# Kernel tuning notes

Hardware: AMD Instinct MI355X
Metric: run time of the kernel (lower is better)

## Reference

```python
"""Hybrid bidirectional encoder trunk: DEPTH post-norm (DeepNorm) layers.

Each layer:  x <- LN(a*x + 0.5*SwiGLU_1(x))                     (macaron half-step FFN)
             x <- LN(a*x + W_out [A | B | C | D](x W_in))          (parallel head groups)
             x <- LN(a*x + 0.5*SwiGLU_2(x))                     (macaron half-step FFN)
with a = (2*DEPTH)^(1/4).  Head groups (4 heads x 64 = 256 output channels each):
  A: windowed GQA (|t-s| <= 128, banded 128-blocks), learned per-head sink logit, ALiBi
  B: multi-head latent attention (low-rank q / kv, decoupled rotary key), dense bidirectional
  C: GQA with per-head RMS-normalised q/k and 2-D axial rotary over the (t//64, t%64) grid
  D: differential attention (softmax1 - lambda*softmax2) with ALiBi and per-head RMSNorm
Input x: (BATCH, SEQ, D_MODEL) float32.  Output: (BATCH, SEQ, D_MODEL).
"""
import math
import jax, jax.numpy as jnp
from jax import lax

D_MODEL = 1024
BATCH = 2
SEQ = 16384
DEPTH = 4

HEAD_DIM = 64
BLK = 128
GRID_W = 64
WIN_HEADS = 4
WIN_KV_HEADS = 2
WINDOW = 128
MLA_HEADS = 4
MLA_Q_RANK = 256
MLA_KV_RANK = 128
MLA_NOPE = 64
MLA_ROPE = 32
MLA_V = 64
AX_HEADS = 4
AX_KV_HEADS = 2
DIFF_HEADS = 4
DIFF_QK = 32
DIFF_V = 64
A_COLS = (WIN_HEADS + 2 * WIN_KV_HEADS) * HEAD_DIM
B_COLS = MLA_Q_RANK + MLA_KV_RANK + MLA_ROPE
C_COLS = (AX_HEADS + 2 * AX_KV_HEADS) * HEAD_DIM
D_COLS = DIFF_HEADS * (4 * DIFF_QK + DIFF_V)
N_IN = A_COLS + B_COLS + C_COLS + D_COLS
D_MIX = WIN_HEADS * HEAD_DIM + MLA_HEADS * MLA_V + AX_HEADS * HEAD_DIM + DIFF_HEADS * DIFF_V
D_FF = 2816
ROPE_BASE = 10000.0
NORM_EPS = 1e-5
NEG_INF = -1e30


def _layer_norm(x, g, b):
    xf = x.astype(jnp.float32)
    mu = jnp.mean(xf, -1, keepdims=True)
    xc = xf - mu
    var = jnp.mean(xc * xc, -1, keepdims=True)
    y = xc * lax.rsqrt(var + NORM_EPS) * g.astype(jnp.float32) + b.astype(jnp.float32)
    return y.astype(x.dtype)


def _rms_norm(x, g):
    xf = x.astype(jnp.float32)
    y = xf * lax.rsqrt(jnp.mean(xf * xf, -1, keepdims=True) + NORM_EPS)
    return (y * g.astype(jnp.float32)).astype(x.dtype)


def _swiglu(h, w_gu, w_down):
    gate, up = jnp.split(h @ w_gu, 2, axis=-1)
    return (jax.nn.silu(gate) * up) @ w_down


def _alibi_slopes(n):
    return 2.0 ** (-8.0 * (jnp.arange(n, dtype=jnp.float32) + 1.0) / n)


def _rope_angles(pos, dim):
    inv = ROPE_BASE ** (-jnp.arange(0, dim, 2, dtype=jnp.float32) / dim)
    ang = pos.astype(jnp.float32)[:, None] * inv[None, :]
    return jnp.cos(ang), jnp.sin(ang)


def _apply_rope(x, cos, sin):
    c = cos[:, None, :]
    s = sin[:, None, :]
    x1, x2 = jnp.split(x.astype(jnp.float32), 2, axis=-1)
    return jnp.concatenate([x1 * c - x2 * s, x1 * s + x2 * c], -1).astype(x.dtype)


def _dense_attention(q, k, v, scale):
    B, S, Hq, Dk = q.shape
    Hkv = k.shape[2]
    G = Hq // Hkv
    nb = S // BLK
    qb = q.reshape(B, nb, BLK, Hkv, G, Dk).transpose(1, 0, 2, 3, 4, 5)

    def block(qi):
        s = jnp.einsum('bqhgd,bkhd->bhgqk', qi, k).astype(jnp.float32) * scale
        p = jax.nn.softmax(s, axis=-1)
        return jnp.einsum('bhgqk,bkhd->bqhgd', p.astype(v.dtype), v)

    o = lax.map(block, qb)
    return o.transpose(1, 0, 2, 3, 4, 5).reshape(B, S, Hq * v.shape[-1])


def _mixer_window(a, sink, slopes):
    B, S, _ = a.shape
    nb = S // BLK
    G = WIN_HEADS // WIN_KV_HEADS
    q, k, v = jnp.split(a, [WIN_HEADS * HEAD_DIM, (WIN_HEADS + WIN_KV_HEADS) * HEAD_DIM], axis=-1)
    qb = q.reshape(B, nb, BLK, WIN_KV_HEADS, G, HEAD_DIM)

    def band(t):
        tp = jnp.pad(t.reshape(B, S, WIN_KV_HEADS, HEAD_DIM), ((0, 0), (BLK, BLK), (0, 0), (0, 0)))
        tp = tp.reshape(B, nb + 2, BLK, WIN_KV_HEADS, HEAD_DIM)
        return jnp.concatenate([tp[:, :-2], tp[:, 1:-1], tp[:, 2:]], axis=2)

    kw = band(k)
    vw = band(v)
    s = jnp.einsum('bnqhgd,bnkhd->bnhgqk', qb, kw).astype(jnp.float32) * (HEAD_DIM ** -0.5)
    dist = jnp.abs(jnp.arange(BLK)[:, None] - jnp.arange(3 * BLK)[None, :] + BLK)
    kpos = jnp.arange(nb)[:, None] * BLK - BLK + jnp.arange(3 * BLK)[None, :]
    allowed = (dist <= WINDOW)[None] & ((kpos >= 0) & (kpos < S))[:, None, :]
    bias = -slopes.reshape(WIN_KV_HEADS, G, 1, 1) * dist.astype(jnp.float32)
    s = jnp.where(allowed[None, :, None, None], s + bias, NEG_INF)
    sink_logit = jnp.broadcast_to(sink.astype(jnp.float32).reshape(1, 1, WIN_KV_HEADS, G, 1, 1),
                                  s.shape[:-1] + (1,))
    p = jax.nn.softmax(jnp.concatenate([s, sink_logit], axis=-1), axis=-1)[..., :-1]
    o = jnp.einsum('bnhgqk,bnkhd->bnqhgd', p.astype(vw.dtype), vw)
    return o.reshape(B, S, WIN_HEADS * HEAD_DIM)


def _mixer_mla(b, q_norm_g, w_uq, kv_norm_g, w_ukv, pos):
    B, S, _ = b.shape
    c_q, c_kv, k_rope = jnp.split(b, [MLA_Q_RANK, MLA_Q_RANK + MLA_KV_RANK], axis=-1)
    q = (_rms_norm(c_q, q_norm_g) @ w_uq).reshape(B, S, MLA_HEADS, MLA_NOPE + MLA_ROPE)
    kv = (_rms_norm(c_kv, kv_norm_g) @ w_ukv).reshape(B, S, MLA_HEADS, MLA_NOPE + MLA_V)
    cos, sin = _rope_angles(pos, MLA_ROPE)
    q = jnp.concatenate([q[..., :MLA_NOPE], _apply_rope(q[..., MLA_NOPE:], cos, sin)], axis=-1)
    k_r = _apply_rope(k_rope[:, :, None, :], cos, sin)
    k = jnp.concatenate([kv[..., :MLA_NOPE], jnp.broadcast_to(k_r, (B, S, MLA_HEADS, MLA_ROPE))], axis=-1)
    v = kv[..., MLA_NOPE:]
    return _dense_attention(q, k, v, (MLA_NOPE + MLA_ROPE) ** -0.5)


def _mixer_axial(c, q_g, k_g):
    B, S, _ = c.shape
    q, k, v = jnp.split(c, [AX_HEADS * HEAD_DIM, (AX_HEADS + AX_KV_HEADS) * HEAD_DIM], axis=-1)
    q = _rms_norm(q.reshape(B, S, AX_HEADS, HEAD_DIM), q_g)
    k = _rms_norm(k.reshape(B, S, AX_KV_HEADS, HEAD_DIM), k_g)
    v = v.reshape(B, S, AX_KV_HEADS, HEAD_DIM)
    rows = S // GRID_W
    row = jnp.repeat(jnp.arange(rows, dtype=jnp.int32), GRID_W)
    col = jnp.tile(jnp.arange(GRID_W, dtype=jnp.int32), rows)
    half = HEAD_DIM // 2
    cr, sr = _rope_angles(row, half)
    cc, sc = _rope_angles(col, half)

    def axial(t):
        return jnp.concatenate([_apply_rope(t[..., :half], cr, sr), _apply_rope(t[..., half:], cc, sc)], axis=-1)

    return _dense_attention(axial(q), axial(k), v, HEAD_DIM ** -0.5)


def _mixer_diff(d, lam_params, subln_g, slopes, layer_idx):
    B, S, _ = d.shape
    H = DIFF_HEADS
    q, k, v = jnp.split(d, [H * 2 * DIFF_QK, H * 4 * DIFF_QK], axis=-1)
    q = q.reshape(B, S, H, 2, DIFF_QK)
    k = k.reshape(B, S, H, 2, DIFF_QK)
    v = v.reshape(B, S, H, DIFF_V)
    lam_init = 0.8 - 0.6 * math.exp(-0.3 * layer_idx)
    lp = lam_params.astype(jnp.float32)
    lam = jnp.exp(jnp.sum(lp[0] * lp[1])) - jnp.exp(jnp.sum(lp[2] * lp[3])) + lam_init
    nb = S // BLK
    qb = q.reshape(B, nb, BLK, H, 2, DIFF_QK).transpose(1, 0, 2, 3, 4, 5)
    kpos = jnp.arange(S)
    scale = DIFF_QK ** -0.5

    def block(args):
        qi, i = args
        tq = i * BLK + jnp.arange(BLK)
        dist = jnp.abs(tq[:, None] - kpos[None, :]).astype(jnp.float32)
        bias = -slopes[:, None, None] * dist
        s = jnp.einsum('bqhmd,bkhmd->bhmqk', qi, k).astype(jnp.float32) * scale + bias[None, :, None]
        p = jax.nn.softmax(s, axis=-1)
        w = p[:, :, 0] - lam * p[:, :, 1]
        return jnp.einsum('bhqk,bkhd->bqhd', w.astype(v.dtype), v)

    o = lax.map(block, (qb, jnp.arange(nb)))
    o = o.transpose(1, 0, 2, 3, 4).reshape(B, S, H, DIFF_V)
    o = _rms_norm(o, subln_g) * (1.0 - lam_init)
    return o.reshape(B, S, H * DIFF_V)


def _token_mixers(h, w_in, sink, mla_q_norm, mla_w_uq, mla_kv_norm, mla_w_ukv,
                  ax_q_norm, ax_k_norm, diff_lambda, diff_subln, w_out, layer_idx):
    S = h.shape[1]
    proj = h @ w_in
    a, b, c, d = jnp.split(proj, [A_COLS, A_COLS + B_COLS, A_COLS + B_COLS + C_COLS], axis=-1)
    pos = jnp.arange(S, dtype=jnp.int32)
    slopes = _alibi_slopes(WIN_HEADS + DIFF_HEADS)
    o_a = _mixer_window(a, sink, slopes[:WIN_HEADS])
    o_b = _mixer_mla(b, mla_q_norm, mla_w_uq, mla_kv_norm, mla_w_ukv, pos)
    o_c = _mixer_axial(c, ax_q_norm, ax_k_norm)
    o_d = _mixer_diff(d, diff_lambda, diff_subln, slopes[WIN_HEADS:], layer_idx)
    return jnp.concatenate([o_a, o_b, o_c, o_d], axis=-1) @ w_out


def setup_inputs(seed: int = 0) -> dict:
    key = jax.random.key(seed)
    ks = jax.random.split(key, 20)
    f32 = jnp.float32
    beta = (8 * DEPTH) ** -0.25

    def nrm(k, shape, scale):
        return jax.random.normal(k, shape, f32) * scale

    return {
        "x": nrm(ks[0], (BATCH, SEQ, D_MODEL), 1.0),
        "w_in": nrm(ks[1], (DEPTH, D_MODEL, N_IN), D_MODEL ** -0.5),
        "win_sink": nrm(ks[2], (DEPTH, WIN_HEADS), 0.5),
        "mla_q_norm": 1.0 + nrm(ks[3], (DEPTH, MLA_Q_RANK), 0.02),
        "mla_w_uq": nrm(ks[4], (DEPTH, MLA_Q_RANK, MLA_HEADS * (MLA_NOPE + MLA_ROPE)), MLA_Q_RANK ** -0.5),
        "mla_kv_norm": 1.0 + nrm(ks[5], (DEPTH, MLA_KV_RANK), 0.02),
        "mla_w_ukv": nrm(ks[6], (DEPTH, MLA_KV_RANK, MLA_HEADS * (MLA_NOPE + MLA_V)), MLA_KV_RANK ** -0.5),
        "ax_q_norm": 1.0 + nrm(ks[7], (DEPTH, HEAD_DIM), 0.02),
        "ax_k_norm": 1.0 + nrm(ks[8], (DEPTH, HEAD_DIM), 0.02),
        "diff_lambda": nrm(ks[9], (DEPTH, 4, DIFF_QK), 0.1),
        "diff_subln": 1.0 + nrm(ks[10], (DEPTH, DIFF_V), 0.02),
        "w_out": nrm(ks[11], (DEPTH, D_MIX, D_MODEL), beta * D_MIX ** -0.5),
        "ffn_w_gu": nrm(ks[12], (DEPTH, 2, D_MODEL, 2 * D_FF), D_MODEL ** -0.5),
        "ffn_w_down": nrm(ks[13], (DEPTH, 2, D_FF, D_MODEL), beta * D_FF ** -0.5),
        "ln_g": 1.0 + nrm(ks[14], (DEPTH, 3, D_MODEL), 0.02),
        "ln_b": nrm(ks[15], (DEPTH, 3, D_MODEL), 0.02),
    }


def reference(x, w_in, win_sink, mla_q_norm, mla_w_uq, mla_kv_norm, mla_w_ukv,
              ax_q_norm, ax_k_norm, diff_lambda, diff_subln, w_out,
              ffn_w_gu, ffn_w_down, ln_g, ln_b):
    alpha = (2 * DEPTH) ** 0.25
    for l in range(DEPTH):
        x = _layer_norm(alpha * x + 0.5 * _swiglu(x, ffn_w_gu[l, 0], ffn_w_down[l, 0]), ln_g[l, 0], ln_b[l, 0])
        mix = _token_mixers(x, w_in[l], win_sink[l], mla_q_norm[l], mla_w_uq[l], mla_kv_norm[l], mla_w_ukv[l],
                            ax_q_norm[l], ax_k_norm[l], diff_lambda[l], diff_subln[l], w_out[l], l)
        x = _layer_norm(alpha * x + mix, ln_g[l, 1], ln_b[l, 1])
        x = _layer_norm(alpha * x + 0.5 * _swiglu(x, ffn_w_gu[l, 1], ffn_w_down[l, 1]), ln_g[l, 2], ln_b[l, 2])
    return x
```

## Files before the change

### kernel.hip

```cpp
#include <hip/hip_runtime.h>
#include <hip/hip_cooperative_groups.h>
#include <cstdio>
#include <cstdint>
#include <cmath>
namespace cg = cooperative_groups;
namespace pg8 {
#define PG8_LAS __attribute__((address_space(3)))
typedef unsigned short bf16_t;
typedef short bf16x8 __attribute__((ext_vector_type(8)));
typedef float f32x4 __attribute__((ext_vector_type(4)));
typedef unsigned u32x4 __attribute__((ext_vector_type(4)));
constexpr int BM = 256, BK = 64, HALF = 128, HTB = HALF * BK * 2  , STAGE_BYTES = 8 * HTB, NXCD = 8, WGM = 4;

__host__ __device__ __forceinline__ int lds_byte(int r, int c) { const int st = (r >> 4) * 2 + (c >> 5), rr = r & 15, cc = c & 31, ob = rr * 64 + cc * 2; return st * 1024 + (ob ^ (((ob >> 9) & 1) << 5)); }
__host__ __device__ __forceinline__ void stage_rc(int b, int& R, int& C) { const int st = b / 1024, sb = b % 1024, swz = sb ^ (((sb >> 9) & 1) << 5); R = (st >> 1) * 16 + swz / 64; C = (st & 1) * 32 + (swz % 64) / 2; }
__host__ __device__ __forceinline__ int perm32(int rho) { const int n = rho >> 4, i = rho & 15; return 8 * (i >> 2) + 4 * n + (i & 3); }

struct Unit { int pm, pn; };
struct Gemm { const bf16_t* A; const bf16_t* Bt; int M, N, K; };

struct StaticOrder {
    int nM, nN, nwg, G, c;
    __host__ __device__ void init(int M, int N, int G_, int c_) { nM = M / BM; nN = N / BM; nwg = nM * nN; G = G_; c = c_; }
    __host__ __device__ bool next(int i, Unit& u) const {
// ... 215 lines not shown
            const char* a1 = cA + (size_t)(t + 1) * kstep;
            const char* a2 = last ? nA : cA + (size_t)(t + 2) * kstep; const char* b2 = last ? nB : cB + (size_t)(t + 2) * kstep;
            const char* a3 = a2 + kstep; const char* b3 = b2 + kstep;
            if (last && has_next) S.a_ready(nxt);
            if constexpr (SP2) {
            PG8_LDB(B0, 0, 0); PG8_LDB(B1, 0, 1); PG8_SCHED; PG8_LDA(At, 0, 0); PG8_STAGE(PG8_SA(1, 1), a1 + hstep, voffA);
            PG8_WAIT_V(8); PG8_WAIT_L(0); PG8_BAR; PG8_MMA(0, 0, At, B0); PG8_MMA(0, 1, At, B1); PG8_BAR; PG8_SCHED;
            PG8_LDA(At, 0, 1); PG8_STAGE(PG8_SB(0, 0), b2, voffB); PG8_STAGE(PG8_SB(0, 1), b2 + hstep, voffB); PG8_STAGE(PG8_SA(0, 0), a2, voffA);
            PG8_WAIT_V(8); PG8_WAIT_L(0); PG8_BAR; PG8_MMA(1, 0, At, B0); PG8_MMA(1, 1, At, B1); PG8_BAR; PG8_SCHED;
            PG8_LDB(B0, 1, 0); PG8_LDB(B1, 1, 1); PG8_SCHED; PG8_LDA(At, 1, 0); PG8_STAGE(PG8_SA(0, 1), a2 + hstep, voffA);
            PG8_WAIT_V(8); PG8_WAIT_L(0); PG8_BAR; PG8_MMA(0, 0, At, B0); PG8_MMA(0, 1, At, B1); PG8_BAR; PG8_SCHED;
            PG8_LDA(At, 1, 1); PG8_STAGE(PG8_SB(1, 0), b3, voffB); PG8_STAGE(PG8_SB(1, 1), b3 + hstep, voffB); PG8_STAGE(PG8_SA(1, 0), a3, voffA);
            PG8_WAIT_V(8); PG8_WAIT_L(0); PG8_BAR; PG8_MMA(1, 0, At, B0); PG8_MMA(1, 1, At, B1); PG8_BAR; PG8_SCHED;
            } else {
            PG8_LDB(B0, 0, 0); PG8_SCHED; PG8_LDA(At, 0, 0); PG8_STAGE(PG8_SA(1, 1), a1 + hstep, voffA);
            PG8_WAIT_L(8); PG8_BAR; PG8_WAIT_L(0); PG8_MMA(0, 0, At, B0); PG8_BAR; PG8_SCHED;
            PG8_LDB(B1, 0, 1); PG8_STAGE(PG8_SB(0, 0), b2, voffB);
            PG8_BAR; PG8_WAIT_L(0); PG8_MMA(0, 1, At, B1); PG8_BAR;
            PG8_LDA(At, 0, 1); PG8_STAGE(PG8_SA(0, 0), a2, voffA);
            PG8_BAR; PG8_WAIT_L(0); PG8_MMA(1, 0, At, B0); PG8_BAR; PG8_SCHED;
            PG8_STAGE(PG8_SB(0, 1), b2 + hstep, voffB);
            PG8_WAIT_V(6); PG8_BAR; PG8_MMA(1, 1, At, B1); PG8_BAR;
            PG8_LDB(B0, 1, 0); PG8_SCHED; PG8_LDA(At, 1, 0); PG8_STAGE(PG8_SA(0, 1), a2 + hstep, voffA);
            PG8_WAIT_L(8); PG8_BAR; PG8_WAIT_L(0); PG8_MMA(0, 0, At, B0); PG8_BAR; PG8_SCHED;
            PG8_LDB(B1, 1, 1); PG8_STAGE(PG8_SB(1, 0), b3, voffB);
            PG8_BAR; PG8_WAIT_L(0); PG8_MMA(0, 1, At, B1); PG8_BAR;
            PG8_LDA(At, 1, 1); PG8_STAGE(PG8_SA(1, 0), a3, voffA);
            PG8_BAR; PG8_WAIT_L(0); PG8_MMA(1, 0, At, B0); PG8_BAR; PG8_SCHED;
            PG8_STAGE(PG8_SB(1, 1), b3 + hstep, voffB);
            PG8_WAIT_V(6); PG8_BAR; PG8_MMA(1, 1, At, B1); PG8_BAR;
            }
        }
        if constexpr (ALIGN_EPI) { if (wr == 0) PG8_BAR; }
        if constexpr (!Epi::AFTER_DRAIN) { E(acc, cur, wr, wc, fr, fq); S.done(cur); }
        if (!has_next) break;
#pragma unroll
        for (int a = 0; a < 2; ++a)
#pragma unroll
            for (int b = 0; b < 2; ++b)
#pragma unroll
                for (int m = 0; m < 4; ++m)
#pragma unroll
                    for (int n = 0; n < 2; ++n) acc[a][b][m][n] = (f32x4){0.f, 0.f, 0.f, 0.f};
        cur = nxt; cA = nA; cB = nB; ++ui;
        if constexpr (ALIGN_EPI) { if (wr == 1) PG8_BAR; }
    }
    PG8_WAIT_V(0);
    if constexpr (!ALIGN_EPI) { if (wr == 0) PG8_BAR; }
    PG8_BAR;
    if constexpr (Epi::AFTER_DRAIN) { E.fused(acc, cur, wr, wc, fr, fq, lds, wid, lane); S.done(cur); }
#undef PG8_SA
#undef PG8_SB
#undef PG8_STAGE
#undef PG8_LDA
#undef PG8_LDB
#undef PG8_MMA
#undef PG8_WAIT_V
#undef PG8_WAIT_L
#undef PG8_BAR
#undef PG8_SCHED
}
}
#define LAS __attribute__((address_space(3)))
typedef unsigned short bf16_t;
typedef short bf16x8 __attribute__((ext_vector_type(8)));
typedef short s16x4 __attribute__((ext_vector_type(4)));
typedef float f32x4 __attribute__((ext_vector_type(4)));
typedef float f32x16 __attribute__((ext_vector_type(16)));
typedef unsigned u32x4 __attribute__((ext_vector_type(4)));
typedef unsigned u32x2 __attribute__((ext_vector_type(2)));
typedef float f32x2_t __attribute__((ext_vector_type(2)));
typedef __bf16 bf16x2_t __attribute__((ext_vector_type(2)));

constexpr int NB = 2, SEQ = 16384, T = NB * SEQ, DM = 1024, DEPTH = 4, DFF = 2816, NGU = 2 * DFF;
constexpr int NIN_SRC = 2208, NPROJ = 3328;
constexpr int PA = 0, PC = 512, PD = 1024, PCQ = 1792, PCKV = 2048, PKR = 2176, PQUP = 2208, PKVUP = 2592, PEND = 3104;
constexpr float LOG2E = 1.4426950408889634f;
constexpr float NORM_EPS = 1e-5f;
constexpr int NWAVES = 8, NTHREADS = 512;
constexpr int LDS_BYTES = 147456;

constexpr size_t MiB = 1u << 20;
constexpr size_t WS_WGU = 0, WS_WD = 88 * MiB, WS_WIN = 132 * MiB, WS_WOUT = 158 * MiB, WS_XB = 166 * MiB;
constexpr size_t WS_H = 230 * MiB, WS_PROJ = 230 * MiB, WS_QB = 438 * MiB, WS_KB = 462 * MiB, WS_VB = 486 * MiB, WS_MIX = 502 * MiB, WS_AUG = 566 * MiB, WS_CTL = 568 * MiB, WS_KMAX = WS_CTL, WS_C12 = WS_CTL + 4096, WS_BAR = WS_CTL + 512 * 1024, WS_STATS = WS_CTL + 1 * MiB, CTL_BYTES = 4 * MiB, WS_END = 572 * MiB;
constexpr int C12_L = 2 * NGU + NPROJ;
constexpr size_t C2_OFF = (size_t)DEPTH * C12_L;
static_assert(pg8::EPI_WS_XB == WS_XB && pg8::EPI_WS_STATS == WS_STATS && pg8::EPI_T == T, "part1's copies of the workspace map");
static_assert(WS_C12 + 2 * C2_OFF * 4 <= WS_BAR && WS_BAR + 3456 * 4 <= WS_STATS, "control region");
static_assert(WS_C12 + 2 * C2_OFF * 4 <= WS_STATS && WS_STATS + (size_t)12 * T * 8 <= WS_CTL + CTL_BYTES, "control region");
constexpr size_t WGU_L = (size_t)2 * NGU * DM, WGU_F = (size_t)NGU * DM;
constexpr size_t WD_L = (size_t)2 * DM * DFF, WD_F = (size_t)DM * DFF;
constexpr size_t WIN_L = (size_t)NPROJ * DM, WOUT_L = (size_t)DM * DM;

struct Params {
    const float* x; const float* w_in; const float* win_sink; const float* mla_q_norm; const float* mla_w_uq; const float* mla_kv_norm; const float* mla_w_ukv;
    const float* ax_q_norm; const float* ax_k_norm; const float* diff_lambda; const float* diff_subln; const float* w_out; const float* ffn_w_gu; const float* ffn_w_down;
    const float* ln_g; const float* ln_b;
    float* out; unsigned char* ws;
    float lam_init[4];
    float inv32[16];
};

typedef const __attribute__((address_space(4))) Params* KP;
#define GETP(name) KP name = (KP)__builtin_amdgcn_kernarg_segment_ptr(); asm volatile("" : "+s"(name))

__device__ __forceinline__ int tid_fresh() { int t = threadIdx.x; asm volatile("" : "+v"(t)); return t; }
__device__ __forceinline__ unsigned pkbf(float lo, float hi) { f32x2_t v = {lo, hi}; bf16x2_t b = __builtin_convertvector(v, bf16x2_t); return __builtin_bit_cast(unsigned, b); }
__device__ __forceinline__ float bflo(unsigned w) { return __builtin_bit_cast(float, w << 16); }
__device__ __forceinline__ float bfhi(unsigned w) { return __builtin_bit_cast(float, w & 0xffff0000u); }
__device__ __forceinline__ float wave_sum(float v) {
#pragma unroll
    for (int o = 1; o < 64; o <<= 1) v += __shfl_xor(v, o);
    return v;
}
__device__ __forceinline__ void unpack8(const u32x4 w, float (&v)[8]) {
    v[0] = bflo(w.x); v[1] = bfhi(w.x); v[2] = bflo(w.y); v[3] = bfhi(w.y); v[4] = bflo(w.z); v[5] = bfhi(w.z); v[6] = bflo(w.w); v[7] = bfhi(w.w);
}
__device__ __forceinline__ u32x4 pack8(const float (&v)[8]) { u32x4 w; w.x = pkbf(v[0], v[1]); w.y = pkbf(v[2], v[3]); w.z = pkbf(v[4], v[5]); w.w = pkbf(v[6], v[7]); return w; }

__device__ __forceinline__ void transpose_item(const float* __restrict__ W, int ldw, int src_col0, float scale, bf16_t* __restrict__ WT, int K, int dst_row0, int k0, LAS float* scr, int lane,
                                               const float* __restrict__ lng, const float* __restrict__ lnb, float* c1, float* c2) {
    if (src_col0 < 0) {
        const int c = lane & 7;
#pragma unroll
        for (int j = 0; j < 4; ++j) { const int n = (lane >> 3) + 8 * j; *(u32x4*)(WT + (size_t)(dst_row0 + n) * K + k0 + 8 * c) = (u32x4){0u, 0u, 0u, 0u}; }
        return;
    }
    float a1 = 0.f, a2 = 0.f;
#pragma unroll
    for (int i = 0; i < 32; ++i) { const int kk = 2 * i + (lane >> 5); float w = W[(size_t)(k0 + kk) * ldw + src_col0 + (lane & 31)] * scale;
        if (lng) { a2 = fmaf(lnb[k0 + kk], w, a2); w *= lng[k0 + kk]; a1 += bflo(pkbf(w, 0.f)); }
        scr[kk * 33 + (lane & 31)] = w; }
    asm volatile("s_waitcnt lgkmcnt(0)" ::: "memory");
    const int c = lane & 7;
#pragma unroll
    for (int j = 0; j < 4; ++j) { const int n = (lane >> 3) + 8 * j; const LAS float* s = scr + (8 * c) * 33 + n;
        u32x4 o; o.x = pkbf(s[0 * 33], s[1 * 33]); o.y = pkbf(s[2 * 33], s[3 * 33]); o.z = pkbf(s[4 * 33], s[5 * 33]); o.w = pkbf(s[6 * 33], s[7 * 33]);
        *(u32x4*)(WT + (size_t)(dst_row0 + n) * K + k0 + 8 * c) = o; }
    asm volatile("s_waitcnt lgkmcnt(0)" ::: "memory");
    if (lng) { a1 += __shfl_xor(a1, 32); a2 += __shfl_xor(a2, 32);
        if (lane < 32) { atomicAdd(c1 + dst_row0 + lane, a1); atomicAdd(c2 + dst_row0 + lane, a2); } }
}

__device__ __forceinline__ void phase0(KP p, LAS unsigned char* lds, int vcu, int G) {
    const int tid = tid_fresh(), lane = tid & 63, wave = __builtin_amdgcn_readfirstlane(tid >> 6);
    LAS float* scr = (LAS float*)(lds + wave * 16384);
    const int gw = vcu * NWAVES + wave, NGW = G * NWAVES;
    bf16_t* wgu = (bf16_t*)(p->ws + WS_WGU); bf16_t* wd = (bf16_t*)(p->ws + WS_WD); bf16_t* win = (bf16_t*)(p->ws + WS_WIN); bf16_t* wout = (bf16_t*)(p->ws + WS_WOUT);
    float* c12 = (float*)(p->ws + WS_C12);
    constexpr int I_GU = 176 * 16, I_WD = 32 * 44, I_IN = 104 * 16, I_OUT = 32 * 16, I_CMP = 128 * 14;
    constexpr int I_LAYER = 2 * I_GU + 2 * I_WD + I_IN + I_OUT + I_CMP;
    for (int it = gw; it < DEPTH * I_LAYER; it += NGW) {
        const int l = it / I_LAYER; int r = it % I_LAYER;
        if (r < 2 * I_GU) { const int f = r / I_GU; r %= I_GU; const int nb = r / 16, kb = r % 16; const int n0 = 32 * nb;
            const int pn = n0 >> 8, bj = (n0 >> 7) & 1, i0 = n0 & 127;
            const int s = 3 * l + 2 * f - 1;
            transpose_item(p->ffn_w_gu + ((size_t)l * 2 + f) * DM * NGU, NGU, bj * DFF + 128 * pn + i0, 1.f, wgu + l * WGU_L + f * WGU_F, DM, n0, 64 * kb, scr, lane,
                           s >= 0 ? p->ln_g + s * DM : nullptr, s >= 0 ? p->ln_b + s * DM : nullptr, c12 + l * C12_L + f * NGU, c12 + C2_OFF + l * C12_L + f * NGU); continue; }
        r -= 2 * I_GU;
        if (r < 2 * I_WD) { const int f = r / I_WD; r %= I_WD; const int nb = r / 44, kb = r % 44;
            transpose_item(p->ffn_w_down + ((size_t)l * 2 + f) * DFF * DM, DM, 32 * nb, 1.f, wd + l * WD_L + f * WD_F, DFF, 32 * nb, 64 * kb, scr, lane, nullptr, nullptr, nullptr, nullptr); continue; }
        r -= 2 * I_WD;
        if (r < I_IN) { const int nb = r / 16, kb = r % 16; const int n0 = 32 * nb; int src; float sc = 1.f;
            if (n0 < PC) { src = n0; if (n0 < 256) sc = 0.125f; }
            else if (n0 < PD) src = 928 + (n0 - PC);
            else if (n0 < PCQ) { src = 1440 + (n0 - PD); if (n0 - PD < 256) sc = 0.17677669529663687f; }
            else if (n0 < PCKV) src = 512 + (n0 - PCQ);
// ... 285 lines not shown
                C0[e] = (d0 <= 128.f) ? fmaf(-slope, d0, C0[e]) : -1e30f; C1[e] = (d1 <= 128.f) ? fmaf(-slope, d1, C1[e]) : -1e30f; } } \
        if (TRACK) { \
        float mx = max3f(C0[0], C1[0], C0[1]); \
        _Pragma("unroll") for (int e = 1; e < 15; e += 2) { mx = max3f(mx, C1[e], C0[e + 1]); mx = max3f(mx, C1[e + 1], C0[e + 2]); } \
        mx = fmaxf(mx, C1[15]); \
        const float mt = xhalf_max(mx) + rc;                     \
        if (__builtin_amdgcn_ballot_w64(mt > M + RESCALE_T) != 0ull) {         \
            ATT_PV(((i) + 1) & 1); \
            _Pragma("unroll") for (int kb = 0; kb < 2; ++kb) _Pragma("unroll") for (int st = 0; st < 2; ++st) pf[kb][st] = qzero; \
            const float Mn = fmaxf(M, mt); const float alpha = __builtin_amdgcn_exp2f((M - Mn) * LOG2E); M = Mn; \
            L *= alpha; \
            _Pragma("unroll") for (int e = 0; e < 16; ++e) { O0[e] *= alpha; O1[e] *= alpha; }        \
        } } \
          \
        const int side_next = HASN ? ATT_SIDE(ATT_KT((i) + 1)) : 0; \
        if (HASN) ATT_KREAD(((i) + 1) & 1, KPRE, NKF); \
        ATT_VREAD(((i) + 1) & 1); \
        if (HASN) ATT_QKM(N0, N1, side_next); \
        ATT_PVM();                                   \
        const float cc = (rc - M) * LOG2E; \
        float ps = 0.f;                                          \
        float ps1 = 0.f; \
        _Pragma("unroll") for (int e = 0; e < 16; ++e) { float t0 = __builtin_fmaf(C0[e], LOG2E, cc), t1 = __builtin_fmaf(C1[e], LOG2E, cc); \
            asm("" : "+v"(t0)); asm("" : "+v"(t1));                 \
            C0[e] = __builtin_amdgcn_exp2f(t0); C1[e] = __builtin_amdgcn_exp2f(t1); \
            float u0 = ps + C0[e], u1 = ps1 + C1[e]; asm("" : "+v"(u0)); asm("" : "+v"(u1)); ps = u0; ps1 = u1; } \
        L += ps + ps1; \
        _Pragma("unroll") for (int st = 0; st < 2; ++st) { u32x4 w0, w1; \
            w0.x = pkbf(C0[8 * st + 0], C0[8 * st + 1]); w0.y = pkbf(C0[8 * st + 2], C0[8 * st + 3]); w0.z = pkbf(C0[8 * st + 4], C0[8 * st + 5]); w0.w = pkbf(C0[8 * st + 6], C0[8 * st + 7]); \
            w1.x = pkbf(C1[8 * st + 0], C1[8 * st + 1]); w1.y = pkbf(C1[8 * st + 2], C1[8 * st + 3]); w1.z = pkbf(C1[8 * st + 4], C1[8 * st + 5]); w1.w = pkbf(C1[8 * st + 6], C1[8 * st + 7]); \
            pf[0][st] = __builtin_bit_cast(bf16x8, w0); pf[1][st] = __builtin_bit_cast(bf16x8, w1); } \
        side_cur = side_next; \
        if (HASN) { __builtin_amdgcn_sched_group_barrier(0x100, 8, 0);        \
            _Pragma("unroll") for (int g_ = 0; g_ < NMF; ++g_) { __builtin_amdgcn_sched_group_barrier(0x008, 1, 0); __builtin_amdgcn_sched_group_barrier(0x100, 2, 0); __builtin_amdgcn_sched_group_barrier(0x002, 6, 0); } } \
        if (HASK2) ATT_STOREK(SS, (i) & 1); \
        ATT_STOREV(SS, (i) & 1); \
        __syncthreads(); } while (0)
    for (int i = 0; i + 4 < nt; i += 2) {
        ATT_ITER(i, s0, s1, n0, n1, B, A, true, true, true);
        ATT_ITER(i + 1, n0, n1, s0, s1, A, B, true, true, true);
    }
    ATT_ITER(nt - 4, s0, s1, n0, n1, B, A, true, true, true);
    ATT_ITER(nt - 3, n0, n1, s0, s1, A, B, true, true, false);
    ATT_ITER(nt - 2, s0, s1, n0, n1, B, A, true, false, false);
    ATT_ITER(nt - 1, n0, n1, s0, s1, A, B, false, false, false);
    ATT_PV((nt - 1) & 1);
    __syncthreads();
#undef ATT_ITER
#undef ATT_LOADK
#undef ATT_LOADV
#undef ATT_STOREK
#undef ATT_STOREV
#undef ATT_KT
#undef ATT_QK
#undef ATT_PV
#undef ATT_KREAD
#undef ATT_QKM
#undef ATT_VREAD
#undef ATT_PVM
#undef ATT_SIDE
    Mout = M; Lout = L;
}

template <int NE> __device__ __forceinline__ float row_norm2(const bf16_t* qrow_ptr) {
    float s = 0.f;
#pragma unroll
    for (int c = 0; c < NE / 8; ++c) { float v[8]; unpack8(((const u32x4*)qrow_ptr)[c], v);
#pragma unroll
        for (int e = 0; e < 8; ++e) s += v[e] * v[e]; }
    return s;
}
__device__ __forceinline__ void store_o(bf16_t* orow, const f32x16& O0, const f32x16& O1, int hi) {
#pragma unroll
    for (int g = 0; g < 4; ++g) {
        u32x2 w0, w1; w0.x = pkbf(O0[4 * g], O0[4 * g + 1]); w0.y = pkbf(O0[4 * g + 2], O0[4 * g + 3]); w1.x = pkbf(O1[4 * g], O1[4 * g + 1]); w1.y = pkbf(O1[4 * g + 2], O1[4 * g + 3]);
        *(u32x2*)(orow + 8 * g + 4 * hi) = w0; *(u32x2*)(orow + 32 + 8 * g + 4 * hi) = w1;
    }
}

__device__ __forceinline__ void attn_phase(KP p, int l, LAS char* lds, int vcu, int G) {
    const bf16_t* proj = (const bf16_t*)(p->ws + WS_PROJ); const bf16_t* qb = (const bf16_t*)(p->ws + WS_QB); const bf16_t* kb = (const bf16_t*)(p->ws + WS_KB); const bf16_t* vb = (const bf16_t*)(p->ws + WS_VB);
    const bf16_t* aug = (const bf16_t*)(p->ws + WS_AUG);
    bf16_t* mix = (bf16_t*)(p->ws + WS_MIX);
    for (int u = vcu; u < 2048; u += G) {
        if (!((ATT_TYPES >> (u >> 9)) & 1)) continue;
        const int tid = tid_fresh(), lane = tid & 63, r32 = lane & 31, hi = lane >> 5; const int wid = __builtin_amdgcn_readfirstlane(tid >> 6);
        const int type = u >> 9, idx = u & 511, bh = idx >> 6, qblk = idx & 63, b = bh >> 2, hd = bh & 3, q0 = qblk * 256;
        const int qrow = q0 + wid * 32 + r32;
        const size_t tok0 = (size_t)b * SEQ;
        bf16_t* orow = mix + (tok0 + qrow) * DM;
        f32x16 O0, O1; float M, L;
        if (type == 0) {
            const int bD = idx >> 8, hD = ((idx >> 6) & 3) ^ (bD ? 3 : 0);
            const size_t tokD = (size_t)bD * SEQ;
            bf16_t* orowD = mix + (tokD + qrow) * DM;
            const float slope = __builtin_amdgcn_exp2f(-(float)(5 + hD));
            const bf16_t* base = proj + tokD * NPROJ + PD;
            const int d0 = q0 / 64;
            LAS float* asave = (LAS float*)(lds + 65536) + tid;
#pragma unroll 1
            for (int mp = 0; mp < 2; ++mp) {
                const bf16_t* Qm = base + 64 * hD + 32 * mp; const bf16_t* Km = base + 256 + 64 * hD + 32 * mp; const bf16_t* Vm = base + 512 + 64 * hD;
                const float kmax = sqrtf(__builtin_bit_cast(float, ((const unsigned*)(p->ws + WS_KMAX))[l * 32 + bD * 8 + hD * 2 + mp]));
                const float bound = sqrtf(row_norm2<32>(Qm + (size_t)qrow * NPROJ)) * kmax * 1.01f;
                M = bound;
                flash_pass<32, 1, true>(lds, Qm, NPROJ, Km, NPROJ, Vm, NPROJ, aug + 16 * hD, q0, d0, 4, 0, 4, slope, O0, O1, M, L);
                float dc = (bound + (20.8f + __logf(2.f / slope)) - (M + __logf(fmaxf(xhalf_sum(L), 1e-37f)))) / slope;
                dc = fminf(fmaxf(dc, 0.f), 1.0e8f);
#pragma unroll
                for (int o = 1; o < 64; o <<= 1) dc = fmaxf(dc, __shfl_xor(dc, o));
                LAS float* red = (LAS float*)(lds + ATT_LDS + 16384);
                if (lane == 0) red[wid] = dc;
                __syncthreads();
#pragma unroll
                for (int w = 0; w < 8; ++w) dc = fmaxf(dc, red[w]);
                __syncthreads();
                const int dci = (int)dc + 1;
                const int lo_key = q0 - dci - 63;
                int ktlo = lo_key <= 0 ? 0 : (lo_key + 63) / 64; int kthi = (q0 + 255 + dci) / 64; if (kthi > SEQ / 64 - 1) kthi = SEQ / 64 - 1;
                if (ktlo > d0) ktlo = d0; if (kthi < d0 + 3) kthi = d0 + 3;
                if (((kthi - ktlo + 1) & 1) != 0) { if (ktlo > 0) --ktlo; else ++kthi; }
                if (kthi - ktlo + 1 == 6) { if (ktlo >= 2) ktlo -= 2; else kthi += 2; }
                const int nR = kthi - (d0 + 3), nL = d0 - ktlo;
                if (nR + nL > 0) flash_pass<32, 1, false>(lds, Qm, NPROJ, Km, NPROJ, Vm, NPROJ, aug + 16 * hD, q0, d0 + 4, nR, ktlo, nR + nL, slope, O0, O1, M, L);
                if (mp == 0) { const float i1 = 1.f / xhalf_sum(L);
#pragma unroll
                    for (int i = 0; i < 16; ++i) { asave[(2 * i) * NTHREADS] = O0[i] * i1; asave[(2 * i + 1) * NTHREADS] = O1[i] * i1; } }
            }
            float lam;
            { const float* lp = p->diff_lambda + l * 128; const float a = (lane < 32) ? lp[lane] * lp[32 + lane] : 0.f, b2 = (lane < 32) ? lp[64 + lane] * lp[96 + lane] : 0.f;
              lam = expf(wave_sum(a)) - expf(wave_sum(b2)) + p->lam_init[l]; }
            const float one_m_li = 1.f - p->lam_init[l];
            const float i2 = lam / xhalf_sum(L);
            float ss = 0.f;
            f32x16 A0, A1;
#pragma unroll
            for (int i = 0; i < 16; ++i) { A0[i] = asave[(2 * i) * NTHREADS] - O0[i] * i2; A1[i] = asave[(2 * i + 1) * NTHREADS] - O1[i] * i2; ss += A0[i] * A0[i] + A1[i] * A1[i]; }
            ss = xhalf_sum(ss);
            const float rs = one_m_li / sqrtf(ss * (1.f / 64.f) + NORM_EPS);
            const float* sg = p->diff_subln + l * 64;
#pragma unroll
            for (int i = 0; i < 16; ++i) { const int dv = (i & 3) + 8 * (i >> 2) + 4 * hi; A0[i] *= rs * sg[dv]; A1[i] *= rs * sg[32 + dv]; }
            store_o(orowD + 768 + 64 * hD, A0, A1, hi);
        } else if (type == 1) {
            M = sqrtf(row_norm2<96>(qb + (tok0 + qrow) * 384 + 96 * hd) * __builtin_bit_cast(float, ((const unsigned*)(p->ws + WS_KMAX))[l * 32 + 16 + b * 4 + hd])) * 1.01f;
            flash_pass<96, 0>(lds, qb + tok0 * 384 + 96 * hd, 384, kb + tok0 * 384 + 96 * hd, 384, vb + tok0 * 256 + 64 * hd, 256, nullptr, q0, q0 / 64, SEQ / 64 - q0 / 64, 0, SEQ / 64, 0.f, O0, O1, M, L);
            const float il = 1.f / xhalf_sum(L);
#pragma unroll
            for (int i = 0; i < 16; ++i) { O0[i] *= il; O1[i] *= il; }
            store_o(orow + 256 + 64 * hd, O0, O1, hi);
        } else if (type == 2) {
            const bf16_t* base = proj + tok0 * NPROJ + PC; const int hk = hd >> 1;
            M = sqrtf(row_norm2<64>(base + (size_t)qrow * NPROJ + 64 * hd) * __builtin_bit_cast(float, ((const unsigned*)(p->ws + WS_KMAX))[l * 32 + 24 + b * 2 + hk])) * 1.01f;
            flash_pass<64, 0>(lds, base + 64 * hd, NPROJ, base + 256 + 64 * hk, NPROJ, base + 384 + 64 * hk, NPROJ, nullptr, q0, q0 / 64, SEQ / 64 - q0 / 64, 0, SEQ / 64, 0.f, O0, O1, M, L);
            const float il = 1.f / xhalf_sum(L);
#pragma unroll
            for (int i = 0; i < 16; ++i) { O0[i] *= il; O1[i] *= il; }
            store_o(orow + 512 + 64 * hd, O0, O1, hi);
        } else {
            const bf16_t* base = proj + tok0 * NPROJ + PA; const int hk = hd >> 1;
            const float slope = __builtin_amdgcn_exp2f(-(float)(1 + hd));
            const int kt0 = (q0 >= 128) ? (q0 - 128) / 64 : 0; int kt1 = (q0 + 256 + 128) / 64; if (kt1 > SEQ / 64) kt1 = SEQ / 64;
            flash_pass<64, 2>(lds, base + 64 * hd, NPROJ, base + 256 + 64 * hk, NPROJ, base + 384 + 64 * hk, NPROJ, nullptr, q0, kt0, kt1 - kt0, 0, kt1 - kt0, slope, O0, O1, M, L);
            const float sink = p->win_sink[l * 4 + hd];
            const float il = 1.f / (xhalf_sum(L) + __builtin_amdgcn_exp2f((sink - M) * LOG2E));
#pragma unroll
            for (int i = 0; i < 16; ++i) { O0[i] *= il; O1[i] *= il; }
            store_o(orow + 64 * hd, O0, O1, hi);
        }
    }
}
}

#define XB_TMO      128
#define XB_XCNT(j)  (256  + 64 * (j))
#define XB_XSUB(j)  (1280 + 64 * (j))
#define XB_XGEN(j)  (2304 + 64 * (j))
#define XB_TOP      3328
#define XB_TOPGEN   3392
#define XCD_BAR_WORDS 3456
#define XB_SPIN_CAP (1u << 22)

__device__ __forceinline__ unsigned xb_ld(unsigned* p)              { return __hip_atomic_load(p, __ATOMIC_RELAXED, __HIP_MEMORY_SCOPE_AGENT); }
__device__ __forceinline__ unsigned xb_add(unsigned* p, unsigned v) { return __hip_atomic_fetch_add(p, v, __ATOMIC_RELAXED, __HIP_MEMORY_SCOPE_AGENT); }
__device__ __forceinline__ unsigned xb_xcc_id() { return (unsigned)__builtin_amdgcn_s_getreg((3 << 11) | 20) & 0xFu; }
#define XB_SPIN(cond, bar) do { unsigned _sp = 0; while (cond) { __builtin_amdgcn_s_sleep(1); \
    if ((++_sp & 255u) == 0u) { if (xb_ld(&(bar)[XB_TMO])) break; if (_sp > XB_SPIN_CAP) { atomicAdd(&(bar)[XB_TMO], 1u); break; } } } } while (0)

struct XcdBarrier {
    unsigned* bar; unsigned x;
    volatile LAS unsigned* st;
};

__device__ __forceinline__ XcdBarrier xcd_barrier_post(unsigned* bar, volatile LAS unsigned* st) {
    XcdBarrier b; b.bar = bar; b.x = xb_xcc_id(); b.st = st;
    if (threadIdx.x == 0) (void)xb_add(&bar[XB_XCNT(b.x)], 1u);
    return b;
}
__device__ __forceinline__ void xcd_barrier_complete(unsigned* bar, unsigned x, unsigned& nloc, unsigned& nx) {
    const unsigned G = gridDim.x * gridDim.y * gridDim.z;
    unsigned sum, cnt, mine, sp = 0u;
    for (;;) {
        sum = 0u; cnt = 0u; mine = 0u;
#pragma unroll
        for (unsigned j = 0; j < 16; ++j) { const unsigned c = xb_ld(&bar[XB_XCNT(j)]); sum += c; cnt += (c > 0u) ? 1u : 0u; mine = (j == x) ? c : mine; }
        if (sum == G) break;
        __builtin_amdgcn_s_sleep(1);
        if ((++sp & 255u) == 0u) { if (xb_ld(&bar[XB_TMO])) break; if (sp > XB_SPIN_CAP) { atomicAdd(&bar[XB_TMO], 1u); break; } }
    }
    nloc = mine > 0u ? mine : 1u; nx = cnt > 0u ? cnt : 1u;
}

__device__ __forceinline__ void xcd_barrier(const XcdBarrier& b) {
    asm volatile("s_waitcnt vmcnt(0)" ::: "memory");
    __syncthreads();
    if (threadIdx.x == 0) {
        unsigned* bar = b.bar;
        __builtin_amdgcn_s_waitcnt(0);
        unsigned nloc = b.st[0], nx = b.st[1];
        if (nloc == 0u) { xcd_barrier_complete(bar, b.x, nloc, nx); b.st[0] = nloc; b.st[1] = nx; }
        const unsigned old = xb_add(&bar[XB_XSUB(b.x)], 1u);
        const unsigned gen = old / nloc;
        if (old + 1u == (gen + 1u) * nloc) {
            __builtin_amdgcn_fence(__ATOMIC_RELEASE, "agent");
            asm volatile("s_waitcnt vmcnt(0)" ::: "memory");
            const unsigned og = xb_add(&bar[XB_TOP], 1u);
            const unsigned tg = og / nx;
            if (og + 1u == (tg + 1u) * nx) xb_add(&bar[XB_TOPGEN], 1u);
            else XB_SPIN(xb_ld(&bar[XB_TOPGEN]) == tg, bar);
            __builtin_amdgcn_fence(__ATOMIC_ACQUIRE, "agent");
            xb_add(&bar[XB_XGEN(b.x)], 1u);
            asm volatile("s_waitcnt vmcnt(0)" ::: "memory");
        } else {
            XB_SPIN(xb_ld(&bar[XB_XGEN(b.x)]) == gen, bar);
            __builtin_amdgcn_fence(__ATOMIC_ACQUIRE, "agent");
            asm volatile("s_waitcnt vmcnt(0)" ::: "memory");
        }
    }
    __syncthreads();
}

#define GRID_SYNC_CG() do { asm volatile("s_waitcnt vmcnt(0) lgkmcnt(0)" ::: "memory"); grid.sync(); __builtin_amdgcn_fence(__ATOMIC_ACQUIRE, "agent"); } while (0)
#define XB_ST ((volatile LAS unsigned*)(lds + LDS_BYTES - 64))
#define GRID_SYNC() do { GETP(pb_); XcdBarrier xb_; xb_.bar = (unsigned*)(pb_->ws + WS_BAR); xb_.x = xb_xcc_id(); xb_.st = XB_ST; xcd_barrier(xb_); } while (0)
#ifndef PH_MASK
#define PH_MASK 255
#endif
__global__ void __launch_bounds__(NTHREADS, 2) mega_fwd(Params p_by_value) {
    extern __shared__ __attribute__((aligned(16))) unsigned char lds_raw[];
    cg::grid_group grid = cg::this_grid();
    LAS unsigned char* lds = (LAS unsigned char*)lds_raw;
// ... 78 lines not shown
```

Baseline: 15.37 ms.

## Replace static attention work striding with per-XCD atomic work queues

The attention phase now takes work units from per-layer, per-XCD atomic counters instead of a fixed stride over a 2048-unit index space. Each XCD (chosen by blockIdx&7) owns one batch/head slice and pulls units in a fixed order, with expensive diff-attention heads first and cheap windowed heads last. The aim is dynamic load balancing across uneven unit costs and better L2 locality per XCD. In exchange it adds an atomic plus two barriers per unit, relies on the counters being zeroed before each run (not shown), and recomputes output row addresses.

Measured after the change: 15.12 ms. No clear change (-1.6%).

```diff
diff --git a/kernel.hip b/kernel.hip
--- a/kernel.hip
+++ b/kernel.hip
@@ -321,7 +321,7 @@
 
 constexpr size_t MiB = 1u << 20;
 constexpr size_t WS_WGU = 0, WS_WD = 88 * MiB, WS_WIN = 132 * MiB, WS_WOUT = 158 * MiB, WS_XB = 166 * MiB;
-constexpr size_t WS_H = 230 * MiB, WS_PROJ = 230 * MiB, WS_QB = 438 * MiB, WS_KB = 462 * MiB, WS_VB = 486 * MiB, WS_MIX = 502 * MiB, WS_AUG = 566 * MiB, WS_CTL = 568 * MiB, WS_KMAX = WS_CTL, WS_C12 = WS_CTL + 4096, WS_BAR = WS_CTL + 512 * 1024, WS_STATS = WS_CTL + 1 * MiB, CTL_BYTES = 4 * MiB, WS_END = 572 * MiB;
+constexpr size_t WS_H = 230 * MiB, WS_PROJ = 230 * MiB, WS_QB = 438 * MiB, WS_KB = 462 * MiB, WS_VB = 486 * MiB, WS_MIX = 502 * MiB, WS_AUG = 566 * MiB, WS_CTL = 568 * MiB, WS_KMAX = WS_CTL, WS_QCTR = WS_CTL + 1024, WS_C12 = WS_CTL + 4096, WS_BAR = WS_CTL + 512 * 1024, WS_STATS = WS_CTL + 1 * MiB, CTL_BYTES = 4 * MiB, WS_END = 572 * MiB;
 constexpr int C12_L = 2 * NGU + NPROJ;
 constexpr size_t C2_OFF = (size_t)DEPTH * C12_L;
 static_assert(pg8::EPI_WS_XB == WS_XB && pg8::EPI_WS_STATS == WS_STATS && pg8::EPI_T == T, "part1's copies of the workspace map");
@@ -773,18 +773,28 @@
     const bf16_t* proj = (const bf16_t*)(p->ws + WS_PROJ); const bf16_t* qb = (const bf16_t*)(p->ws + WS_QB); const bf16_t* kb = (const bf16_t*)(p->ws + WS_KB); const bf16_t* vb = (const bf16_t*)(p->ws + WS_VB);
     const bf16_t* aug = (const bf16_t*)(p->ws + WS_AUG);
     bf16_t* mix = (bf16_t*)(p->ws + WS_MIX);
-    for (int u = vcu; u < 2048; u += G) {
-        if (!((ATT_TYPES >> (u >> 9)) & 1)) continue;
+    for (;;) {
+        const int qx = (int)(blockIdx.x & 7u);
         const int tid = tid_fresh(), lane = tid & 63, r32 = lane & 31, hi = lane >> 5; const int wid = __builtin_amdgcn_readfirstlane(tid >> 6);
-        const int type = u >> 9, idx = u & 511, bh = idx >> 6, qblk = idx & 63, b = bh >> 2, hd = bh & 3, q0 = qblk * 256;
+        LAS unsigned* slot = (LAS unsigned*)(lds + ATT_LDS + 16384 + 64);
+        if (tid == 0) *slot = __hip_atomic_fetch_add((unsigned*)(p->ws + WS_QCTR) + l * 8 + qx, 1u, __ATOMIC_RELAXED, __HIP_MEMORY_SCOPE_AGENT);
+        __syncthreads();
+        const int j = __builtin_amdgcn_readfirstlane((int)*slot);
+        __syncthreads();
+        if (j >= 256) break;
+        int type, hd, qblk; const int b = qx >> 2;
+        if (j < 16) { type = 0; hd = 3; qblk = 16 * (qx & 3) + j; }
+        else if (j < 80) { type = 1; hd = qx & 3; qblk = j - 16; }
+        else if (j < 144) { type = 2; hd = qx & 3; qblk = j - 80; }
+        else if (j < 192) { type = 0; hd = 2 - ((j - 144) >> 4); qblk = 16 * (qx & 3) + ((j - 144) & 15); }
+        else { type = 3; hd = qx & 3; qblk = j - 192; }
+        const int q0 = qblk * 256;
         const int qrow = q0 + wid * 32 + r32;
         const size_t tok0 = (size_t)b * SEQ;
-        bf16_t* orow = mix + (tok0 + qrow) * DM;
         f32x16 O0, O1; float M, L;
         if (type == 0) {
-            const int bD = idx >> 8, hD = ((idx >> 6) & 3) ^ (bD ? 3 : 0);
+            const int bD = b, hD = hd;
             const size_t tokD = (size_t)bD * SEQ;
-            bf16_t* orowD = mix + (tokD + qrow) * DM;
             const float slope = __builtin_amdgcn_exp2f(-(float)(5 + hD));
             const bf16_t* base = proj + tokD * NPROJ + PD;
             const int d0 = q0 / 64;
@@ -832,14 +842,14 @@
             const float* sg = p->diff_subln + l * 64;
 #pragma unroll
             for (int i = 0; i < 16; ++i) { const int dv = (i & 3) + 8 * (i >> 2) + 4 * hi; A0[i] *= rs * sg[dv]; A1[i] *= rs * sg[32 + dv]; }
-            store_o(orowD + 768 + 64 * hD, A0, A1, hi);
+            { const int t2 = tid_fresh(); store_o(mix + (tokD + q0 + (t2 >> 6) * 32 + (t2 & 31)) * DM + 768 + 64 * hD, A0, A1, (t2 >> 5) & 1); }
         } else if (type == 1) {
             M = sqrtf(row_norm2<96>(qb + (tok0 + qrow) * 384 + 96 * hd) * __builtin_bit_cast(float, ((const unsigned*)(p->ws + WS_KMAX))[l * 32 + 16 + b * 4 + hd])) * 1.01f;
             flash_pass<96, 0>(lds, qb + tok0 * 384 + 96 * hd, 384, kb + tok0 * 384 + 96 * hd, 384, vb + tok0 * 256 + 64 * hd, 256, nullptr, q0, q0 / 64, SEQ / 64 - q0 / 64, 0, SEQ / 64, 0.f, O0, O1, M, L);
             const float il = 1.f / xhalf_sum(L);
 #pragma unroll
             for (int i = 0; i < 16; ++i) { O0[i] *= il; O1[i] *= il; }
-            store_o(orow + 256 + 64 * hd, O0, O1, hi);
+            { const int t2 = tid_fresh(); store_o(mix + (tok0 + q0 + (t2 >> 6) * 32 + (t2 & 31)) * DM + 256 + 64 * hd, O0, O1, (t2 >> 5) & 1); }
         } else if (type == 2) {
             const bf16_t* base = proj + tok0 * NPROJ + PC; const int hk = hd >> 1;
             M = sqrtf(row_norm2<64>(base + (size_t)qrow * NPROJ + 64 * hd) * __builtin_bit_cast(float, ((const unsigned*)(p->ws + WS_KMAX))[l * 32 + 24 + b * 2 + hk])) * 1.01f;
@@ -847,7 +857,7 @@
             const float il = 1.f / xhalf_sum(L);
 #pragma unroll
             for (int i = 0; i < 16; ++i) { O0[i] *= il; O1[i] *= il; }
-            store_o(orow + 512 + 64 * hd, O0, O1, hi);
+            { const int t2 = tid_fresh(); store_o(mix + (tok0 + q0 + (t2 >> 6) * 32 + (t2 & 31)) * DM + 512 + 64 * hd, O0, O1, (t2 >> 5) & 1); }
         } else {
             const bf16_t* base = proj + tok0 * NPROJ + PA; const int hk = hd >> 1;
             const float slope = __builtin_amdgcn_exp2f(-(float)(1 + hd));
@@ -857,7 +867,7 @@
             const float il = 1.f / (xhalf_sum(L) + __builtin_amdgcn_exp2f((sink - M) * LOG2E));
 #pragma unroll
             for (int i = 0; i < 16; ++i) { O0[i] *= il; O1[i] *= il; }
-            store_o(orow + 64 * hd, O0, O1, hi);
+            { const int t2 = tid_fresh(); store_o(mix + (tok0 + q0 + (t2 >> 6) * 32 + (t2 & 31)) * DM + 64 * hd, O0, O1, (t2 >> 5) & 1); }
         }
     }
 }
```
